# Optimization experiments

Measured on AMD Instinct MI355X. Metric: run time of the kernel, lower is better.

The kernel has to match this reference:

```python
"""One inference step of a 4-layer hybrid decoder trunk (interleaved multi-scale pooling / GLA
mixers, squared-ReLU MLP, DeepNorm post-LayerNorm), run for a prompt group and a sample group
that share the same weights.

Inputs:
  x_prompt  (BATCH, SEQ, D_MODEL)            new sequences, positions 0..SEQ-1
  x_sample  (DEC_BATCH, DEC_SEQ, D_MODEL)    new tokens at positions PAST_LEN..PAST_LEN+DEC_SEQ-1
  state_pool (N_POOL_LAYERS, DEC_BATCH, POOL_CTX, D_MODEL)  last 15 input rows of each pooling layer
  state_gla  (N_GLA_LAYERS, DEC_BATCH, GLA_HEADS, GLA_DK, GLA_DV)  GLA recurrent state per layer/head
  weights (see setup_inputs)
Outputs (tuple):
  y_prompt          (BATCH, SEQ, D_MODEL)
  y_sample          (DEC_BATCH, DEC_SEQ, D_MODEL)
  new_pool_prompt   (N_POOL_LAYERS, BATCH, POOL_CTX, D_MODEL)
  new_gla_prompt    (N_GLA_LAYERS, BATCH, GLA_HEADS, GLA_DK, GLA_DV)
  new_pool_sample   (N_POOL_LAYERS, DEC_BATCH, POOL_CTX, D_MODEL)
  new_gla_sample    (N_GLA_LAYERS, DEC_BATCH, GLA_HEADS, GLA_DK, GLA_DV)
Layer i uses mixer (i mod 2): 0 = causal multi-scale pooling, 1 = gated linear attention.
Each layer: x <- LN(alpha*x + mixer(x)); x <- LN(alpha*x + mlp(x)).
"""
import jax, jax.numpy as jnp
from jax import lax

D_MODEL = 2048
BATCH = 4
SEQ = 2048
DEPTH = 4
DEC_BATCH = 128
DEC_SEQ = 1
PAST_LEN = 16384

N_MIXERS = 2
POOL_WINDOWS = (2, 4, 8, 16)
N_POOL_GROUPS = len(POOL_WINDOWS)
POOL_GROUP = D_MODEL // N_POOL_GROUPS
POOL_CTX = max(POOL_WINDOWS) - 1
GLA_HEADS = 4
GLA_KEY_DIM = D_MODEL // 2
GLA_VAL_DIM = D_MODEL
GLA_DK = GLA_KEY_DIM // GLA_HEADS
GLA_DV = GLA_VAL_DIM // GLA_HEADS
GLA_GATE_RANK = 16
GLA_GATE_TEMP = 16.0
GLA_CHUNK = 16
GLA_IN = 2 * GLA_KEY_DIM + 2 * GLA_VAL_DIM + GLA_GATE_RANK
D_FF = 4 * D_MODEL
LN_EPS = 1e-5
RMS_EPS = 1e-5
DN_ALPHA = (2 * DEPTH) ** 0.25
DN_BETA = (8 * DEPTH) ** -0.25
N_POOL_LAYERS = (DEPTH + 1) // 2
N_GLA_LAYERS = DEPTH // 2


def layer_norm(x, g, b):
    xf = x.astype(jnp.float32)
    mu = jnp.mean(xf, axis=-1, keepdims=True)
    var = jnp.mean(jnp.square(xf - mu), axis=-1, keepdims=True)
    y = (xf - mu) * lax.rsqrt(var + LN_EPS) * g.astype(jnp.float32) + b.astype(jnp.float32)
    return y.astype(x.dtype)


def pool_mixer(x_ctx, x, pos0, w_groups, scale):
    """Causal multi-scale pooling: per channel group, trailing mean over w positions minus the token.
    x_ctx: (B, n_ctx, D) earlier rows (absolute position of x_ctx[:,0] is pos0); x: (B, L, D).
    Returns mixer output (B, L, D) and the last POOL_CTX rows of [x_ctx; x]."""
    n_ctx = x_ctx.shape[1]
    L = x.shape[1]
    xe = jnp.concatenate([x_ctx, x.astype(x_ctx.dtype)], axis=1)
    cs = jnp.cumsum(xe.astype(jnp.float32), axis=1)
    pos = pos0 + n_ctx + jnp.arange(L, dtype=jnp.int32)
    xf = x.astype(jnp.float32)
    outs = []
    for g, w in enumerate(POOL_WINDOWS):
        sl = slice(g * POOL_GROUP, (g + 1) * POOL_GROUP)
        csp = jnp.pad(cs[..., sl], ((0, 0), (w, 0), (0, 0)))
        win = csp[:, n_ctx + w:] - csp[:, n_ctx:n_ctx + L]
        count = jnp.minimum(pos + 1, w).astype(jnp.float32)[None, :, None]
        p = win / count - xf[..., sl]
        outs.append(jnp.einsum('blc,cd->bld', p, w_groups[g].astype(jnp.float32)))
    y = jnp.concatenate(outs, axis=-1) * scale.astype(jnp.float32)
    new_state = xe[:, -POOL_CTX:]
    return y.astype(x.dtype), new_state


def gla_mixer(x, s0, w_in, w_gate_up, gate_bias, norm_w, w_out):
    """Gated linear attention, per-token recurrence S_t = diag(a_t) S_{t-1} + k_t^T v_t, o_t = q_t S_t,
    evaluated in chunks of GLA_CHUNK with exact per-token causality. s0: (B, H, DK, DV)."""
    B, L, _ = x.shape
    K, V = GLA_KEY_DIM, GLA_VAL_DIM
    proj = jnp.einsum('bld,de->ble', x, w_in)
    q, k, v, og, gk_low = jnp.split(proj, [K, 2 * K, 2 * K + V, 2 * K + 2 * V], axis=-1)
    gk = jnp.einsum('blr,rk->blk', gk_low, w_gate_up) + gate_bias
    log_a = jax.nn.log_sigmoid(gk.astype(jnp.float32)) / GLA_GATE_TEMP
    q = q.astype(jnp.float32).reshape(B, L, GLA_HEADS, GLA_DK) * (GLA_DK ** -0.5)
    k = k.astype(jnp.float32).reshape(B, L, GLA_HEADS, GLA_DK)
    v = v.astype(jnp.float32).reshape(B, L, GLA_HEADS, GLA_DV)
    log_a = log_a.reshape(B, L, GLA_HEADS, GLA_DK)
    C = min(GLA_CHUNK, L)
    n_chunks = -(-L // C)
    pad = n_chunks * C - L

    def to_chunks(t):
        t = jnp.pad(t, ((0, 0), (0, pad), (0, 0), (0, 0)))
        t = t.reshape(B, n_chunks, C, GLA_HEADS, t.shape[-1])
        return jnp.transpose(t, (1, 0, 3, 2, 4))

    mask = jnp.tril(jnp.ones((C, C), dtype=bool))[:, :, None]

    def step(S, inp):
        qc, kc, vc, lac = inp
        bcum = jnp.cumsum(lac, axis=2)
        diff = bcum[:, :, :, None, :] - bcum[:, :, None, :, :]
        decay = jnp.exp(jnp.where(mask, diff, -jnp.inf))
        attn = jnp.einsum('bhik,bhjk,bhijk->bhij', qc, kc, decay)
        o = jnp.einsum('bhij,bhjv->bhiv', attn, vc) + \
            jnp.einsum('bhik,bhkv->bhiv', qc * jnp.exp(bcum), S)
        b_last = bcum[:, :, -1:, :]
        S_new = S * jnp.exp(b_last[:, :, 0, :, None]) + \
            jnp.einsum('bhjk,bhjv->bhkv', kc * jnp.exp(b_last - bcum), vc)
        return S_new, o

    S_final, o = lax.scan(step, s0.astype(jnp.float32),
                          (to_chunks(q), to_chunks(k), to_chunks(v), to_chunks(log_a)))
    o = jnp.transpose(o, (1, 0, 3, 2, 4)).reshape(B, n_chunks * C, GLA_HEADS, GLA_DV)[:, :L]
    o = o * lax.rsqrt(jnp.mean(jnp.square(o), axis=-1, keepdims=True) + RMS_EPS) * norm_w.astype(jnp.float32)
    o = o.reshape(B, L, V) * jax.nn.silu(og.astype(jnp.float32))
    y = jnp.einsum('blv,vd->bld', o.astype(x.dtype), w_out)
    return y, S_final.astype(x.dtype)


def sq_relu_mlp(x, w1, b1, w2, b2):
    h = jnp.square(jax.nn.relu(jnp.einsum('bld,df->blf', x, w1) + b1))
    return jnp.einsum('blf,fd->bld', h, w2) + b2


def trunk(x, pool_ctx, gla_init, pos0, pool_w, pool_scale, gla_w_in, gla_w_gate_up, gla_gate_bias,
          gla_norm_w, gla_w_out, ln_mix_g, ln_mix_b, mlp_w1, mlp_b1, mlp_w2, mlp_b2, ln_ffn_g, ln_ffn_b):
    pool_states, gla_states = [], []
    for i in range(DEPTH):
        j = i // N_MIXERS
        if i % N_MIXERS == 0:
            ctx = x[:, :0] if pool_ctx is None else pool_ctx[j]
            h, st = pool_mixer(ctx, x, pos0, pool_w[j], pool_scale[j])
            pool_states.append(st)
        else:
            s0 = (jnp.zeros((x.shape[0], GLA_HEADS, GLA_DK, GLA_DV), jnp.float32)
                  if gla_init is None else gla_init[j])
            h, st = gla_mixer(x, s0, gla_w_in[j], gla_w_gate_up[j], gla_gate_bias[j],
                              gla_norm_w[j], gla_w_out[j])
            gla_states.append(st)
        x = layer_norm(DN_ALPHA * x + h, ln_mix_g[i], ln_mix_b[i])
        x = layer_norm(DN_ALPHA * x + sq_relu_mlp(x, mlp_w1[i], mlp_b1[i], mlp_w2[i], mlp_b2[i]),
                       ln_ffn_g[i], ln_ffn_b[i])
    return x, jnp.stack(pool_states), jnp.stack(gla_states)


def setup_inputs(seed: int = 0) -> dict:
    key = jax.random.key(seed)
    ks = jax.random.split(key, 24)
    f32 = jnp.float32
    nrm = lambda k, shape, s: jax.random.normal(k, shape, f32) * s
    return {
        "x_prompt": nrm(ks[0], (BATCH, SEQ, D_MODEL), 1.0),
        "x_sample": nrm(ks[1], (DEC_BATCH, DEC_SEQ, D_MODEL), 1.0),
        "state_pool": nrm(ks[2], (N_POOL_LAYERS, DEC_BATCH, POOL_CTX, D_MODEL), 1.0),
        "state_gla": nrm(ks[3], (N_GLA_LAYERS, DEC_BATCH, GLA_HEADS, GLA_DK, GLA_DV), 0.5),
        "pool_w": nrm(ks[4], (N_POOL_LAYERS, N_POOL_GROUPS, POOL_GROUP, POOL_GROUP), POOL_GROUP ** -0.5 * DN_BETA),
        "pool_scale": 1.0 + nrm(ks[5], (N_POOL_LAYERS, D_MODEL), 0.1),
        "gla_w_in": nrm(ks[6], (N_GLA_LAYERS, D_MODEL, GLA_IN), D_MODEL ** -0.5),
        "gla_w_gate_up": nrm(ks[7], (N_GLA_LAYERS, GLA_GATE_RANK, GLA_KEY_DIM), GLA_GATE_RANK ** -0.5),
        "gla_gate_bias": nrm(ks[8], (N_GLA_LAYERS, GLA_KEY_DIM), 0.1),
        "gla_norm_w": 1.0 + nrm(ks[9], (N_GLA_LAYERS, GLA_DV), 0.1),
        "gla_w_out": nrm(ks[10], (N_GLA_LAYERS, GLA_VAL_DIM, D_MODEL), GLA_VAL_DIM ** -0.5 * DN_BETA),
        "ln_mix_g": 1.0 + nrm(ks[11], (DEPTH, D_MODEL), 0.1),
        "ln_mix_b": nrm(ks[12], (DEPTH, D_MODEL), 0.02),
        "mlp_w1": nrm(ks[13], (DEPTH, D_MODEL, D_FF), D_MODEL ** -0.5),
        "mlp_b1": nrm(ks[14], (DEPTH, D_FF), 0.02),
        "mlp_w2": nrm(ks[15], (DEPTH, D_FF, D_MODEL), D_FF ** -0.5 * DN_BETA),
        "mlp_b2": nrm(ks[16], (DEPTH, D_MODEL), 0.02),
        "ln_ffn_g": 1.0 + nrm(ks[17], (DEPTH, D_MODEL), 0.1),
        "ln_ffn_b": nrm(ks[18], (DEPTH, D_MODEL), 0.02),
    }


def reference(x_prompt, x_sample, state_pool, state_gla, pool_w, pool_scale, gla_w_in, gla_w_gate_up,
              gla_gate_bias, gla_norm_w, gla_w_out, ln_mix_g, ln_mix_b, mlp_w1, mlp_b1, mlp_w2, mlp_b2,
              ln_ffn_g, ln_ffn_b):
    y_prompt, new_pool_prompt, new_gla_prompt = trunk(
        x_prompt, None, None, 0, pool_w, pool_scale, gla_w_in, gla_w_gate_up, gla_gate_bias,
        gla_norm_w, gla_w_out, ln_mix_g, ln_mix_b, mlp_w1, mlp_b1, mlp_w2, mlp_b2, ln_ffn_g, ln_ffn_b)
    y_sample, new_pool_sample, new_gla_sample = trunk(
        x_sample, state_pool, state_gla, PAST_LEN - POOL_CTX, pool_w, pool_scale, gla_w_in,
        gla_w_gate_up, gla_gate_bias, gla_norm_w, gla_w_out, ln_mix_g, ln_mix_b, mlp_w1, mlp_b1,
        mlp_w2, mlp_b2, ln_ffn_g, ln_ffn_b)
    return (y_prompt, y_sample, new_pool_prompt, new_gla_prompt, new_pool_sample, new_gla_sample)
```

## Files before the change

kernel.hip:

```cpp
#include <hip/hip_runtime.h>
#include <cstdio>
#include <cstdint>

#ifndef MK_N_LAUNCHES
#define MK_N_LAUNCHES 1
#endif

#define GAS __attribute__((address_space(1)))
#define LAS __attribute__((address_space(3)))
typedef unsigned short bf16;
typedef unsigned v4u __attribute__((ext_vector_type(4)));
typedef unsigned v2u __attribute__((ext_vector_type(2)));
typedef float f32x4 __attribute__((ext_vector_type(4)));
typedef float f32x16 __attribute__((ext_vector_type(16)));
typedef short bf16x8 __attribute__((ext_vector_type(8)));

constexpr int D = 2048, MP = 8192, MS = 128, MT = 8320, DFF = 8192, SEQ = 2048, NBAT = 4, NH = 4, DK = 256, DV = 512, KD = 1024;
constexpr int GIN = 6160, NRANK = 16, CH = 64, NCH = 32, PCTX = 15;
constexpr float ALPHA = 1.6817928305074290f;
constexpr float LN_EPS = 1e-5f, RMS_EPS = 1e-5f;
constexpr int NPHASE = 31;
constexpr int NWAVES = 8;

constexpr size_t O_YP = 0, O_YS = 16777216, O_PP = 17039360, O_GP = 17285120, O_PS = 21479424, O_GS = 29343744, O_END = 163561472;

constexpr size_t MiB = 1u << 20;
constexpr size_t WS_CTL = 0, CTL_ZERO_BYTES = 1 * MiB;
constexpr size_t WS_WP = 1 * MiB, WS_WIN = 5 * MiB, WS_WOUT = 54 * MiB, WS_W1 = 70 * MiB, WS_W2 = 198 * MiB;
constexpr size_t WS_X32 = 326 * MiB, WS_XB = 391 * MiB, WS_Y32 = 424 * MiB, WS_PB = 488 * MiB, WS_OB = 521 * MiB, WS_HB = 554 * MiB;
constexpr size_t WS_QK = 684 * MiB, WS_OG = 716 * MiB, WS_VT = 748 * MiB, WS_QT = 780 * MiB, WS_KT = 812 * MiB, WS_ST = 828 * MiB;
// ... 247 lines not shown
__device__ __forceinline__ void tr_item(const float* W, int ldw, int k0, int n0, bf16* WT, int ldk, int drow0, LAS float* scr, int lane) {
    const int lc = lane & 15, lr = lane >> 4;
#pragma unroll 4
    for (int i = 0; i < 16; ++i) {
        const int kk = 4 * i + lr;
        const f32x4 v = *(const f32x4*)(W + (size_t)(k0 + kk) * ldw + n0 + 4 * lc);
        LAS float* s = scr + kk * 65 + 4 * lc;
        s[0] = v[0]; s[1] = v[1]; s[2] = v[2]; s[3] = v[3];
    }
    LDS_WAIT(); asm volatile("" ::: "memory");
    const int c = lane & 7;
#pragma unroll
    for (int j = 0; j < 8; ++j) { const int n = (lane >> 3) + 8 * j; const LAS float* s = scr + (8 * c) * 65 + n;
        v4u o; o.x = cvt_pk_bf16(s[0 * 65], s[1 * 65]); o.y = cvt_pk_bf16(s[2 * 65], s[3 * 65]); o.z = cvt_pk_bf16(s[4 * 65], s[5 * 65]); o.w = cvt_pk_bf16(s[6 * 65], s[7 * 65]);
        *(v4u*)(WT + (size_t)(drow0 + n) * ldk + k0 + 8 * c) = o; }
    LDS_WAIT(); asm volatile("" ::: "memory");
}

struct Ctx { unsigned char* ws; float* out; const float* sgla; };
struct Ptrs {
    const float *state_gla, *pool_scale, *w_gu, *gate_bias, *norm_w, *ln_mix_g, *ln_mix_b, *b1, *b2, *ln_ffn_g, *ln_ffn_b, *WSUM;
    float* out;
    bf16 *WP, *WIN, *WOUT, *W1, *W2, *XB, *PB, *OB, *HB, *QK, *OG, *VT, *QT, *KT, *ST;
    float *X32, *Y32, *DEC, *GKL, *SQKV, *SLAB;
};
__device__ __forceinline__ Ptrs make_ptrs(const Ctx& C) {
    Ptrs P; unsigned char* ws = C.ws; float* par = (float*)(ws + WS_PAR);
    P.state_gla = C.sgla; P.out = C.out;
    P.pool_scale = par + PAR_PSCALE; P.w_gu = par + PAR_WGU; P.gate_bias = par + PAR_GBIAS; P.norm_w = par + PAR_NORMW; P.ln_mix_g = par + PAR_LNMG; P.ln_mix_b = par + PAR_LNMB;
    P.b1 = par + PAR_B1; P.b2 = par + PAR_B2; P.ln_ffn_g = par + PAR_LNFG; P.ln_ffn_b = par + PAR_LNFB; P.WSUM = (const float*)(ws + WS_WSUM);
    P.WP = (bf16*)(ws + WS_WP); P.WIN = (bf16*)(ws + WS_WIN); P.WOUT = (bf16*)(ws + WS_WOUT); P.W1 = (bf16*)(ws + WS_W1); P.W2 = (bf16*)(ws + WS_W2);
    P.XB = (bf16*)(ws + WS_XB); P.PB = (bf16*)(ws + WS_PB); P.OB = (bf16*)(ws + WS_OB); P.HB = (bf16*)(ws + WS_HB);
    P.QK = (bf16*)(ws + WS_QK); P.OG = (bf16*)(ws + WS_OG); P.VT = (bf16*)(ws + WS_VT); P.QT = (bf16*)(ws + WS_QT); P.KT = (bf16*)(ws + WS_KT); P.ST = (bf16*)(ws + WS_ST);
    P.X32 = (float*)(ws + WS_X32); P.Y32 = (float*)(ws + WS_Y32); P.DEC = (float*)(ws + WS_DEC); P.GKL = (float*)(ws + WS_GKL); P.SQKV = (float*)(ws + WS_SQKV); P.SLAB = (float*)(ws + WS_SLAB);
    return P;
}

struct Args { const float* in[19]; float* out; unsigned char* ws; int ph_lo, ph_hi; };
__device__ __forceinline__ void copy_par(const float* src, float* dst, int n, int gtid, int NGT) { for (int e = gtid; e < n; e += NGT) dst[e] = src[e]; }
__device__ __forceinline__ void prologue_phase(const Args& A, LAS unsigned char* lds, int bid, int G) {
    const int tid = fresh_tid(), lane = tid & 63, wave = __builtin_amdgcn_readfirstlane(tid >> 6);
    const int gw = bid * NWAVES + wave, NGW = G * NWAVES, gtid = bid * (NWAVES * 64) + tid, NGT = G * NWAVES * 64;
    unsigned char* ws = A.ws;
    const float *xp = A.in[0], *xs = A.in[1], *state_pool = A.in[2], *pool_w = A.in[4], *w_in = A.in[6], *w_out = A.in[10], *w1 = A.in[13], *w2 = A.in[15];
    bf16 *WP = (bf16*)(ws + WS_WP), *WIN = (bf16*)(ws + WS_WIN), *WOUT = (bf16*)(ws + WS_WOUT), *W1 = (bf16*)(ws + WS_W1), *W2 = (bf16*)(ws + WS_W2);
    LAS float* scr = (LAS float*)(lds + wave * 16640);
    constexpr int T_POOL = 8 * 64, T_IN = 2 * 32 * 96, T_OUT = 2 * 32 * 32, T_1 = 4 * 32 * 128, T_2 = 4 * 128 * 32;
    constexpr int NT = T_POOL + T_IN + T_OUT + T_1 + T_2;
    for (int it = gw; it < NT; it += NGW) {
        int r = it;
        if (r < T_POOL) { const int mtx = r >> 6, t = r & 63, kb = t >> 3, nb = t & 7;
            tr_item(pool_w + (size_t)mtx * 512 * 512, 512, kb * 64, nb * 64, WP + (size_t)mtx * 512 * 512, 512, nb * 64, scr, lane); continue; }
        r -= T_POOL;
        if (r < T_IN) { const int l = r / (32 * 96), t = r % (32 * 96), kb = t / 96, nb = t % 96; const int n0 = nb * 64;
            const int drow = n0 < 2048 ? n0 : (n0 < 4096 ? n0 + 2048 : n0 - 2048);
            tr_item(w_in + (size_t)l * D * GIN, GIN, kb * 64, n0, WIN + (size_t)l * WIN_LAYER, D, drow, scr, lane); continue; }
        r -= T_IN;
        if (r < T_OUT) { const int l = r >> 10, t = r & 1023, kb = t >> 5, nb = t & 31;
            tr_item(w_out + (size_t)l * D * D, D, kb * 64, nb * 64, WOUT + (size_t)l * D * D, D, nb * 64, scr, lane); continue; }
        r -= T_OUT;
        if (r < T_1) { const int l = r >> 12, t = r & 4095, kb = t >> 7, nb = t & 127;
            tr_item(w1 + (size_t)l * D * DFF, DFF, kb * 64, nb * 64, W1 + (size_t)l * D * DFF, D, nb * 64, scr, lane); continue; }
        r -= T_1;
        { const int l = r >> 12, t = r & 4095, kb = t >> 5, nb = t & 31;
            tr_item(w2 + (size_t)l * DFF * D, D, kb * 64, nb * 64, W2 + (size_t)l * DFF * D, DFF, nb * 64, scr, lane); }
    }
    for (int e = gtid; e < 2 * NRANK * D; e += NGT) { const int l = e / (NRANK * D), rem = e % (NRANK * D), n = rem / D, k = rem % D;
        const float v = w_in[(size_t)l * D * GIN + (size_t)k * GIN + 6144 + n];
        WIN[(size_t)l * WIN_LAYER + (size_t)(6144 + n) * D + k] = (bf16)(cvt_pk_bf16(v, 0.f) & 0xffffu); }
    float* X32 = (float*)(ws + WS_X32); bf16* XB = (bf16*)(ws + WS_XB);
    for (int e = gtid; e < MT * D / 4; e += NGT) {
        const size_t o = (size_t)e * 4; const int r = (int)(o / D);
        const f32x4 v = r < MP ? *(const f32x4*)(xp + o) : *(const f32x4*)(xs + (o - (size_t)MP * D));
        *(f32x4*)(X32 + o) = v;
        v2u w; w.x = cvt_pk_bf16(v[0], v[1]); w.y = cvt_pk_bf16(v[2], v[3]); *(v2u*)(XB + o) = w;
    }
    float* par = (float*)(ws + WS_PAR);
    copy_par(A.in[5], par + PAR_PSCALE, 2 * D, gtid, NGT);           copy_par(A.in[7], par + PAR_WGU, 2 * NRANK * KD, gtid, NGT);
    copy_par(A.in[8], par + PAR_GBIAS, 2 * KD, gtid, NGT);           copy_par(A.in[9], par + PAR_NORMW, 2 * DV, gtid, NGT);
    copy_par(A.in[11], par + PAR_LNMG, 4 * D, gtid, NGT);            copy_par(A.in[12], par + PAR_LNMB, 4 * D, gtid, NGT);
    copy_par(A.in[14], par + PAR_B1, 4 * DFF, gtid, NGT);            copy_par(A.in[16], par + PAR_B2, 4 * D, gtid, NGT);
    copy_par(A.in[17], par + PAR_LNFG, 4 * D, gtid, NGT);            copy_par(A.in[18], par + PAR_LNFB, 4 * D, gtid, NGT);
    float* WSUM = (float*)(ws + WS_WSUM);
    for (int e = gtid; e < 2 * MS * (D / 4); e += NGT) {
        const int c = (e % (D / 4)) * 4, js = e / (D / 4);
        const int w = 2 << (c >> 9);
        const float* ctx = state_pool + (size_t)js * PCTX * D + c;
        float* octx = A.out + O_PS + (size_t)js * PCTX * D + c;
        f32x4 s = (f32x4){0.f, 0.f, 0.f, 0.f};
        for (int i = 0; i < PCTX; ++i) { const f32x4 cv = *(const f32x4*)(ctx + (size_t)i * D);
            if (i >= PCTX - (w - 1)) s += cv;
            if (i >= 1) *(f32x4*)(octx + (size_t)(i - 1) * D) = cv; }
        *(f32x4*)(WSUM + (size_t)js * D + c) = s;
    }
}

__device__ __forceinline__ void ln_phase(const Ptrs& P, int nsplit, const float* bias, const float* scale, const float* gam, const float* bet, bool last, int gw, int NGW, int lane) {
    for (int r = gw; r < MT; r += NGW) {
        f32x4 v[8];
        const float* xr = P.X32 + (size_t)r * D;
        if (r < MP) { const float* yr = P.Y32 + (size_t)r * D;
#pragma unroll
            for (int j = 0; j < 8; ++j) v[j] = *(const f32x4*)(yr + 4 * lane + 256 * j);
        } else {
#pragma unroll
            for (int j = 0; j < 8; ++j) v[j] = (f32x4){0.f, 0.f, 0.f, 0.f};
            for (int s = 0; s < nsplit; ++s) { const float* yr = P.SLAB + ((size_t)s * MS + (r - MP)) * D;
#pragma unroll
                for (int j = 0; j < 8; ++j) v[j] += *(const f32x4*)(yr + 4 * lane + 256 * j); }
        }
        float sum = 0.f;
#pragma unroll
        for (int j = 0; j < 8; ++j) { const int c = 4 * lane + 256 * j;
            if (bias) v[j] += *(const f32x4*)(bias + c);
            if (scale) v[j] *= *(const f32x4*)(scale + c);
            v[j] += ALPHA * *(const f32x4*)(xr + c);
            sum += (v[j][0] + v[j][1]) + (v[j][2] + v[j][3]); }
        const float mean = wave_sum(sum) * (1.f / D); float s2 = 0.f;
#pragma unroll
        for (int j = 0; j < 8; ++j) { v[j] = v[j] - mean; s2 += (v[j][0] * v[j][0] + v[j][1] * v[j][1]) + (v[j][2] * v[j][2] + v[j][3] * v[j][3]); }
        const float rstd = 1.0f / sqrtf(wave_sum(s2) * (1.f / D) + LN_EPS);
        float* o32 = last ? (r < MP ? P.out + O_YP + (size_t)r * D : P.out + O_YS + (size_t)(r - MP) * D) : P.X32 + (size_t)r * D;
        bf16* ob = P.XB + (size_t)r * D;
#pragma unroll
        for (int j = 0; j < 8; ++j) { const int c = 4 * lane + 256 * j;
            const f32x4 y = v[j] * rstd * *(const f32x4*)(gam + c) + *(const f32x4*)(bet + c);
            *(f32x4*)(o32 + c) = y;
            if (!last) { v2u w; w.x = cvt_pk_bf16(y[0], y[1]); w.y = cvt_pk_bf16(y[2], y[3]); *(v2u*)(ob + c) = w; } }
    }
}

__device__ __forceinline__ void pool_prep_phase(const Ptrs& P, int j, int bid, int G, int tid) {
    const int c = tid * 4, g = tid >> 7, w = 2 << g;
    const float* X = P.X32;
    for (int blk = bid; blk < MP / 32; blk += G) {
        const int r0 = blk * 32, b = r0 / SEQ, l0 = r0 % SEQ;
        f32x4 s = (f32x4){0.f, 0.f, 0.f, 0.f};
        for (int i = 1; i < w; ++i) { const int l = l0 - i; if (l >= 0) s += *(const f32x4*)(X + (size_t)(b * SEQ + l) * D + c); }
        for (int t = 0; t < 32; ++t) {
            const int l = l0 + t; const size_t ro = (size_t)(r0 + t) * D + c;
            const f32x4 xv = *(const f32x4*)(X + ro);
            s += xv;
            const float inv = 1.0f / (float)(l + 1 < w ? l + 1 : w);
            const f32x4 p = s * inv - xv;
            v2u o; o.x = cvt_pk_bf16(p[0], p[1]); o.y = cvt_pk_bf16(p[2], p[3]); *(v2u*)(P.PB + ro) = o;
            const int lo = l - w + 1; if (lo >= 0) s -= *(const f32x4*)(X + (size_t)(b * SEQ + lo) * D + c);
            if (l >= SEQ - PCTX) *(f32x4*)(P.out + O_PP + ((size_t)(j * NBAT + b) * PCTX + (l - (SEQ - PCTX))) * D + c) = xv;
        }
    }
    for (int sidx = bid; sidx < MS; sidx += G) {
        const size_t ro = (size_t)(MP + sidx) * D + c;
        const f32x4 xv = *(const f32x4*)(X + ro);
        const f32x4 s = xv + *(const f32x4*)(P.WSUM + (size_t)(j * MS + sidx) * D + c);
        *(f32x4*)(P.out + O_PS + ((size_t)(j * MS + sidx) * PCTX + (PCTX - 1)) * D + c) = xv;
        const f32x4 p = s * (1.0f / (float)w) - xv;
        v2u o; o.x = cvt_pk_bf16(p[0], p[1]); o.y = cvt_pk_bf16(p[2], p[3]); *(v2u*)(P.PB + ro) = o;
    }
}

template <int NT, class F>
__device__ __forceinline__ void micro_unit(const bf16* A, int lda, const bf16* Bt, int ldb, int Kc, int wid, int lane, const F& store) {
    const int fr = lane & 15, fq = lane >> 4;
    const bf16* ap = A + (size_t)(wid * 16 + fr) * lda + fq * 8;
    const bf16* bp = Bt + (size_t)fr * ldb + fq * 8;
    f32x4 acc[NT];
#pragma unroll
    for (int n = 0; n < NT; ++n) acc[n] = (f32x4){0.f, 0.f, 0.f, 0.f};
    for (int k = 0; k < Kc; k += 128) {
        bf16x8 a[4], b[4][NT];
#pragma unroll
        for (int kk = 0; kk < 4; ++kk) { a[kk] = *(const bf16x8*)(ap + k + kk * 32);
#pragma unroll
            for (int n = 0; n < NT; ++n) b[kk][n] = *(const bf16x8*)(bp + (size_t)n * 16 * ldb + k + kk * 32); }
#pragma unroll
        for (int kk = 0; kk < 4; ++kk)
#pragma unroll
            for (int n = 0; n < NT; ++n) acc[n] = __builtin_amdgcn_mfma_f32_16x16x32_bf16(b[kk][n], a[kk], acc[n], 0, 0, 0);
    }
#pragma unroll
    for (int n = 0; n < NT; ++n) store(wid * 16 + fr, n * 16 + 4 * fq, acc[n]);
}

__device__ __forceinline__ void gla_prep_item(const Ptrs& P, int j, int item, LAS unsigned char* lds, int tid) {
    const int h = item & 3, c = (item >> 2) & 31, b = item >> 7;
    const int k = tid & 255, half = tid >> 8, col = h * DK + k;
    const int t0 = b * SEQ + c * CH + half * 32;
    LAS float* tot = (LAS float*)lds;
    float wg[NRANK];
#pragma unroll
    for (int r = 0; r < NRANK; ++r) wg[r] = P.w_gu[(size_t)j * NRANK * KD + (size_t)r * KD + col];
    const float gb = P.gate_bias[(size_t)j * KD + col];
    float bc[32]; float run = 0.f;
#pragma unroll
    for (int t = 0; t < 32; ++t) {
        const float* gl = P.GKL + (size_t)(t0 + t) * NRANK;
        float gsum = gb;
#pragma unroll
        for (int r = 0; r < NRANK; ++r) gsum += gl[r] * wg[r];
        run += logsigmoidf(gsum) * (1.0f / 16.0f);
        bc[t] = run;
    }
    tot[half * 256 + k] = run;
    LDS_WAIT(); __syncthreads();
// ... 195 lines not shown
    }
    __syncthreads();
}

__global__ void __launch_bounds__(NWAVES * 64, 2) mk_fwd(Args args) {
    extern __shared__ __attribute__((aligned(16))) unsigned char lds_raw[];
    LAS unsigned char* lds = (LAS unsigned char*)lds_raw;
    const int G = gridDim.x, bid = blockIdx.x;
    Ctx C; C.ws = args.ws; C.out = args.out; C.sgla = args.in[3];
    const int lo = args.ph_lo, hi = args.ph_hi;
#define IN(k) (lo <= (k) && (k) < hi)
#if MK_N_LAUNCHES == 1
    volatile LAS unsigned* MISC = (volatile LAS unsigned*)(lds + MISC_OFF);
    if (threadIdx.x < 64) MISC[threadIdx.x] = 0u;
    __syncthreads();
    XcdBarrier bar = xcd_barrier_post((unsigned*)(args.ws + WS_CTL) + CW_BAR, MISC + 8);
#define SEAM(k) do { if (IN(k) && IN((k) + 1)) xcd_barrier(bar); } while (0)
#else
#define SEAM(k) do { } while (0)
#endif
#define PH_IDS const int tid = fresh_tid(), lane = tid & 63, wave = __builtin_amdgcn_readfirstlane(tid >> 6); (void)lane; (void)wave; const Ptrs P = make_ptrs(C)
#define PH_GW const int gw = bid * NWAVES + wave, NGW = G * NWAVES

    if (IN(0)) { prologue_phase(args, lds, bid, G); }
    SEAM(0);

    for (int layer = 0; layer < 4; ++layer) {
        const int jj = layer >> 1;
        const int pb = 1 + jj * 15 + (layer & 1) * 6;
        int pm;
        if ((layer & 1) == 0) {
            if (IN(pb)) { PH_IDS; pool_prep_phase(P, jj, bid, G, tid); }
            SEAM(pb);
            if (IN(pb + 1)) { PH_IDS;
                pg8::Gemm g{P.PB, P.WP + (size_t)jj * 4 * 512 * 512, D, 512, 512, 1, 512 * 2};
                pg8::StaticOrder S; S.init(MP, D, G, bid);
                pg8::EpiF32 E{P.Y32, D};
                pg8::gemm_phase<pg8::EpiF32, pg8::StaticOrder, true>(lds, g, S, E);
                for (int u = bid; u < 64; u += G) {
                    const int gidx = u >> 4, ct = u & 15;
                    float* slab = P.SLAB + gidx * 512 + ct * 32;
                    micro_unit<2>(P.PB + (size_t)MP * D + gidx * 512, D, P.WP + ((size_t)(jj * 4 + gidx) * 512 + ct * 32) * 512, 512, 512, wave, lane,
                        [=](int r, int cc, const f32x4& v) { *(f32x4*)(slab + (size_t)r * D + cc) = v; });
                }
            }
            SEAM(pb + 1);
            if (IN(pb + 2)) { PH_IDS; PH_GW; ln_phase(P, 1, nullptr, P.pool_scale + (size_t)jj * D, P.ln_mix_g + (size_t)layer * D, P.ln_mix_b + (size_t)layer * D, false, gw, NGW, lane); }
            SEAM(pb + 2);
            pm = pb + 3;
        } else {
            if (IN(pb)) { PH_IDS;
                const bf16* win = P.WIN + (size_t)jj * WIN_LAYER;
                {
                    pg8::Gemm g{P.XB, win, D, D, D, 0, 0};
                    pg8::StaticOrder S; S.init(MP, 4096, G, bid);
                    pg8::EpiBf16<0> E{P.QK, D, nullptr, 2048, (size_t)(WS_OG - WS_QK) / 2};
                    pg8::gemm_phase<pg8::EpiBf16<0>, pg8::StaticOrder, true>(lds, g, S, E);
                }
                {
                    pg8::Gemm g{win + (size_t)4096 * D, P.XB, D, D, D, 0, 0};
                    pg8::StaticOrder S; S.init(2048, MP, G, bid);
                    pg8::EpiBf16<0> E{P.VT, MP, nullptr, 0, 0};
                    pg8::gemm_phase<pg8::EpiBf16<0>, pg8::StaticOrder, true>(lds, g, S, E);
                }
                for (int u = bid; u < 192 + 65; u += G) {
                    if (u < 192) {
                        float* o = P.SQKV + u * 32;
                        micro_unit<2>(P.XB + (size_t)MP * D, D, win + (size_t)u * 32 * D, D, D, wave, lane,
                            [=](int r, int cc, const f32x4& v) { *(f32x4*)(o + (size_t)r * 6144 + cc) = v; });
                    } else {
                        const int rb = u - 192;
                        float* o = P.GKL + (size_t)rb * 128 * NRANK;
                        micro_unit<1>(P.XB + (size_t)rb * 128 * D, D, win + (size_t)6144 * D, D, D, wave, lane,
                            [=](int r, int cc, const f32x4& v) { *(f32x4*)(o + (size_t)r * NRANK + cc) = v; });
                    }
                }
            }
            SEAM(pb);
            if (IN(pb + 1)) { PH_IDS;
                for (int it = bid; it < 512; it += G) gla_prep_item(P, jj, it, lds, tid);
                for (int it = bid; it < 512; it += G) gla_decode_item(P, jj, it, lds, tid);
            }
            SEAM(pb + 1);
            if (IN(pb + 2)) { PH_IDS; for (int u = bid; u < 256; u += G) gla_scan_item(P, jj, u, wave, lane); }
            SEAM(pb + 2);
            if (IN(pb + 3)) { PH_IDS; for (int it = bid; it < 512; it += G) gla_out_item(P, jj, it, lds, wave, lane); }
            SEAM(pb + 3);
            if (IN(pb + 4)) { PH_IDS;
                pg8::Gemm g{P.OB, P.WOUT + (size_t)jj * D * D, D, D, D, 0, 0};
                pg8::StaticOrder S; S.init(MP, D, G, bid);
                pg8::EpiF32 E{P.Y32, D};
                pg8::gemm_phase<pg8::EpiF32, pg8::StaticOrder, true>(lds, g, S, E);
                for (int u = bid; u < 256; u += G) {
                    const int ct = u & 63, ks = u >> 6;
                    float* slab = P.SLAB + (size_t)ks * MS * D + ct * 32;
                    micro_unit<2>(P.OB + (size_t)MP * D + ks * 512, D, P.WOUT + (size_t)jj * D * D + (size_t)ct * 32 * D + ks * 512, D, 512, wave, lane,
                        [=](int r, int cc, const f32x4& v) { *(f32x4*)(slab + (size_t)r * D + cc) = v; });
                }
            }
            SEAM(pb + 4);
            if (IN(pb + 5)) { PH_IDS; PH_GW; ln_phase(P, 4, nullptr, nullptr, P.ln_mix_g + (size_t)layer * D, P.ln_mix_b + (size_t)layer * D, false, gw, NGW, lane); }
            SEAM(pb + 5);
            pm = pb + 6;
        }
        if (IN(pm)) { PH_IDS;
            const bf16* w1 = P.W1 + (size_t)layer * D * DFF; const float* b1 = P.b1 + (size_t)layer * DFF;
            pg8::Gemm g{P.XB, w1, D, D, D, 0, 0};
            pg8::StaticOrder S; S.init(MP, DFF, G, bid);
            pg8::EpiBf16<1> E{P.HB, DFF, b1, 0, 0};
            pg8::gemm_phase<pg8::EpiBf16<1>, pg8::StaticOrder, true>(lds, g, S, E);
            for (int u = bid; u < 256; u += G) {
                bf16* o = P.HB + (size_t)MP * DFF + u * 32; const float* bb = b1 + u * 32;
                micro_unit<2>(P.XB + (size_t)MP * D, D, w1 + (size_t)u * 32 * D, D, D, wave, lane,
                    [=](int r, int cc, const f32x4& v) { const f32x4 bv = *(const f32x4*)(bb + cc); float y[4];
#pragma unroll
                        for (int e = 0; e < 4; ++e) { const float a = fmaxf(v[e] + bv[e], 0.f); y[e] = a * a; }
                        v2u w; w.x = cvt_pk_bf16(y[0], y[1]); w.y = cvt_pk_bf16(y[2], y[3]); *(v2u*)(o + (size_t)r * DFF + cc) = w; });
            }
        }
        SEAM(pm);
        if (IN(pm + 1)) { PH_IDS;
            const bf16* w2 = P.W2 + (size_t)layer * DFF * D;
            pg8::Gemm g{P.HB, w2, DFF, DFF, DFF, 0, 0};
            pg8::StaticOrder S; S.init(MP, D, G, bid);
            pg8::EpiF32 E{P.Y32, D};
            pg8::gemm_phase<pg8::EpiF32, pg8::StaticOrder, true>(lds, g, S, E);
            for (int u = bid; u < 256; u += G) {
                const int ct = u & 63, ks = u >> 6;
                float* slab = P.SLAB + (size_t)ks * MS * D + ct * 32;
                micro_unit<2>(P.HB + (size_t)MP * DFF + ks * 2048, DFF, w2 + (size_t)ct * 32 * DFF + ks * 2048, DFF, 2048, wave, lane,
                    [=](int r, int cc, const f32x4& v) { *(f32x4*)(slab + (size_t)r * D + cc) = v; });
            }
        }
        SEAM(pm + 1);
        if (IN(pm + 2)) { PH_IDS; PH_GW; ln_phase(P, 4, P.b2 + (size_t)layer * D, nullptr, P.ln_ffn_g + (size_t)layer * D, P.ln_ffn_b + (size_t)layer * D, layer == 3, gw, NGW, lane); }
        if (layer < 3) SEAM(pm + 2);
    }
#undef IN
#undef SEAM
}

extern "C" void kernel_launch(void* const* d_in, const int* in_sizes, int n_in, void* d_out, int out_size, void* d_ws, size_t ws_size, hipStream_t stream) {
    static int grid = 0;
    if (grid == 0) {
        if (n_in != 19 || (size_t)out_size != O_END || ws_size < WS_END) { fprintf(stderr, "kernel_launch: unexpected shapes: n_in %d out %d ws %zu\n", n_in, out_size, ws_size); grid = -1; return; }
        int dev = 0, cus = 0, per_cu = 0;
        if (hipGetDevice(&dev) != hipSuccess || hipDeviceGetAttribute(&cus, hipDeviceAttributeMultiprocessorCount, dev) != hipSuccess) { grid = -1; return; }
        if (hipFuncSetAttribute((const void*)mk_fwd, hipFuncAttributeMaxDynamicSharedMemorySize, LDS_BYTES) != hipSuccess) { fprintf(stderr, "kernel_launch: hipFuncSetAttribute failed\n"); grid = -1; return; }
        if (hipOccupancyMaxActiveBlocksPerMultiprocessor(&per_cu, (const void*)mk_fwd, NWAVES * 64, LDS_BYTES) != hipSuccess || per_cu < 1)
            fprintf(stderr, "kernel_launch: occupancy query reports %d workgroups per CU\n", per_cu);
        (void)hipGetLastError();
        grid = cus;
    }
// ... 14 lines not shown
```

Measured before the change: 4.432 ms.

## Drop fp32 residual buffers, use bf16 GEMM outputs, restructure decode micro-GEMM

The fp32 X32/Y32 residual and GEMM-output buffers are replaced with bf16: GEMM epilogues write bf16 and LayerNorm reads the residual from the bf16 activation copy. The aim is to cut global memory traffic in the LN, pooling and epilogue phases. The decode micro-GEMM now splits K across all 8 waves, each covering all 128 rows, and reduces partial sums through LDS, which adds barriers. Pool-state outputs for layer 0 move into the prologue, and repeat-count macros (set to 1) are added for per-phase timing. Keeping the residual in bf16 loses precision relative to the fp32 reference.

```diff
diff --git a/kernel.hip b/kernel.hip
--- a/kernel.hip
+++ b/kernel.hip
@@ -6,6 +6,13 @@
 #define MK_N_LAUNCHES 1
 #endif
 
+#define RP_PRO 1
+#define RP_POOL 1
+#define RP_MLP 1
+#define RP_GLAGEMM 1
+#define RP_GLAMIX 1
+#define RP_MICRO 1
+#define RP_DEC 1
 #define GAS __attribute__((address_space(1)))
 #define LAS __attribute__((address_space(3)))
 typedef unsigned short bf16;
@@ -299,7 +306,8 @@
     const float *state_gla, *pool_scale, *w_gu, *gate_bias, *norm_w, *ln_mix_g, *ln_mix_b, *b1, *b2, *ln_ffn_g, *ln_ffn_b, *WSUM;
     float* out;
     bf16 *WP, *WIN, *WOUT, *W1, *W2, *XB, *PB, *OB, *HB, *QK, *OG, *VT, *QT, *KT, *ST;
-    float *X32, *Y32, *DEC, *GKL, *SQKV, *SLAB;
+    bf16* YB;
+    float *DEC, *GKL, *SQKV, *SLAB;
 };
 __device__ __forceinline__ Ptrs make_ptrs(const Ctx& C) {
     Ptrs P; unsigned char* ws = C.ws; float* par = (float*)(ws + WS_PAR);
@@ -309,7 +317,7 @@
     P.WP = (bf16*)(ws + WS_WP); P.WIN = (bf16*)(ws + WS_WIN); P.WOUT = (bf16*)(ws + WS_WOUT); P.W1 = (bf16*)(ws + WS_W1); P.W2 = (bf16*)(ws + WS_W2);
     P.XB = (bf16*)(ws + WS_XB); P.PB = (bf16*)(ws + WS_PB); P.OB = (bf16*)(ws + WS_OB); P.HB = (bf16*)(ws + WS_HB);
     P.QK = (bf16*)(ws + WS_QK); P.OG = (bf16*)(ws + WS_OG); P.VT = (bf16*)(ws + WS_VT); P.QT = (bf16*)(ws + WS_QT); P.KT = (bf16*)(ws + WS_KT); P.ST = (bf16*)(ws + WS_ST);
-    P.X32 = (float*)(ws + WS_X32); P.Y32 = (float*)(ws + WS_Y32); P.DEC = (float*)(ws + WS_DEC); P.GKL = (float*)(ws + WS_GKL); P.SQKV = (float*)(ws + WS_SQKV); P.SLAB = (float*)(ws + WS_SLAB);
+    P.YB = (bf16*)(ws + WS_Y32); P.DEC = (float*)(ws + WS_DEC); P.GKL = (float*)(ws + WS_GKL); P.SQKV = (float*)(ws + WS_SQKV); P.SLAB = (float*)(ws + WS_SLAB);
     return P;
 }
 
@@ -345,12 +353,13 @@
     for (int e = gtid; e < 2 * NRANK * D; e += NGT) { const int l = e / (NRANK * D), rem = e % (NRANK * D), n = rem / D, k = rem % D;
         const float v = w_in[(size_t)l * D * GIN + (size_t)k * GIN + 6144 + n];
         WIN[(size_t)l * WIN_LAYER + (size_t)(6144 + n) * D + k] = (bf16)(cvt_pk_bf16(v, 0.f) & 0xffffu); }
-    float* X32 = (float*)(ws + WS_X32); bf16* XB = (bf16*)(ws + WS_XB);
+    bf16* XB = (bf16*)(ws + WS_XB);
     for (int e = gtid; e < MT * D / 4; e += NGT) {
-        const size_t o = (size_t)e * 4; const int r = (int)(o / D);
+        const size_t o = (size_t)e * 4; const int r = (int)(o / D), c = (int)(o % D);
         const f32x4 v = r < MP ? *(const f32x4*)(xp + o) : *(const f32x4*)(xs + (o - (size_t)MP * D));
-        *(f32x4*)(X32 + o) = v;
         v2u w; w.x = cvt_pk_bf16(v[0], v[1]); w.y = cvt_pk_bf16(v[2], v[3]); *(v2u*)(XB + o) = w;
+        if (r < MP) { const int b = r / SEQ, l = r % SEQ; if (l >= SEQ - PCTX) *(f32x4*)(A.out + O_PP + ((size_t)b * PCTX + (l - (SEQ - PCTX))) * D + c) = v; }
+        else *(f32x4*)(A.out + O_PS + ((size_t)(r - MP) * PCTX + (PCTX - 1)) * D + c) = v;
     }
     float* par = (float*)(ws + WS_PAR);
     copy_par(A.in[5], par + PAR_PSCALE, 2 * D, gtid, NGT);           copy_par(A.in[7], par + PAR_WGU, 2 * NRANK * KD, gtid, NGT);
@@ -372,90 +381,142 @@
     }
 }
 
+__device__ __forceinline__ void unpack8(const v4u w, float (&f)[8]) {
+    f[0] = __uint_as_float(w.x << 16); f[1] = __uint_as_float(w.x & 0xffff0000u); f[2] = __uint_as_float(w.y << 16); f[3] = __uint_as_float(w.y & 0xffff0000u);
+    f[4] = __uint_as_float(w.z << 16); f[5] = __uint_as_float(w.z & 0xffff0000u); f[6] = __uint_as_float(w.w << 16); f[7] = __uint_as_float(w.w & 0xffff0000u);
+}
 __device__ __forceinline__ void ln_phase(const Ptrs& P, int nsplit, const float* bias, const float* scale, const float* gam, const float* bet, bool last, int gw, int NGW, int lane) {
     for (int r = gw; r < MT; r += NGW) {
-        f32x4 v[8];
-        const float* xr = P.X32 + (size_t)r * D;
-        if (r < MP) { const float* yr = P.Y32 + (size_t)r * D;
-#pragma unroll
-            for (int j = 0; j < 8; ++j) v[j] = *(const f32x4*)(yr + 4 * lane + 256 * j);
+        float v[4][8];
+        const bf16* xr = P.XB + (size_t)r * D;
+        if (r < MP) { const bf16* yr = P.YB + (size_t)r * D;
+#pragma unroll
+            for (int j = 0; j < 4; ++j) unpack8(*(const v4u*)(yr + 8 * lane + 512 * j), v[j]);
         } else {
 #pragma unroll
-            for (int j = 0; j < 8; ++j) v[j] = (f32x4){0.f, 0.f, 0.f, 0.f};
+            for (int j = 0; j < 4; ++j)
+#pragma unroll
+                for (int e = 0; e < 8; ++e) v[j][e] = 0.f;
             for (int s = 0; s < nsplit; ++s) { const float* yr = P.SLAB + ((size_t)s * MS + (r - MP)) * D;
 #pragma unroll
-                for (int j = 0; j < 8; ++j) v[j] += *(const f32x4*)(yr + 4 * lane + 256 * j); }
+                for (int j = 0; j < 4; ++j) { const f32x4 a = *(const f32x4*)(yr + 8 * lane + 512 * j), b = *(const f32x4*)(yr + 8 * lane + 512 * j + 4);
+#pragma unroll
+                    for (int e = 0; e < 4; ++e) { v[j][e] += a[e]; v[j][4 + e] += b[e]; } } }
         }
         float sum = 0.f;
 #pragma unroll
-        for (int j = 0; j < 8; ++j) { const int c = 4 * lane + 256 * j;
-            if (bias) v[j] += *(const f32x4*)(bias + c);
-            if (scale) v[j] *= *(const f32x4*)(scale + c);
-            v[j] += ALPHA * *(const f32x4*)(xr + c);
-            sum += (v[j][0] + v[j][1]) + (v[j][2] + v[j][3]); }
+        for (int j = 0; j < 4; ++j) { const int c = 8 * lane + 512 * j;
+            float xv[8]; unpack8(*(const v4u*)(xr + c), xv);
+            if (bias) { const f32x4 a = *(const f32x4*)(bias + c), b = *(const f32x4*)(bias + c + 4);
+#pragma unroll
+                for (int e = 0; e < 4; ++e) { v[j][e] += a[e]; v[j][4 + e] += b[e]; } }
+            if (scale) { const f32x4 a = *(const f32x4*)(scale + c), b = *(const f32x4*)(scale + c + 4);
+#pragma unroll
+                for (int e = 0; e < 4; ++e) { v[j][e] *= a[e]; v[j][4 + e] *= b[e]; } }
+#pragma unroll
+            for (int e = 0; e < 8; ++e) { v[j][e] += ALPHA * xv[e]; sum += v[j][e]; } }
         const float mean = wave_sum(sum) * (1.f / D); float s2 = 0.f;
 #pragma unroll
-        for (int j = 0; j < 8; ++j) { v[j] = v[j] - mean; s2 += (v[j][0] * v[j][0] + v[j][1] * v[j][1]) + (v[j][2] * v[j][2] + v[j][3] * v[j][3]); }
+        for (int j = 0; j < 4; ++j)
+#pragma unroll
+            for (int e = 0; e < 8; ++e) { v[j][e] -= mean; s2 += v[j][e] * v[j][e]; }
         const float rstd = 1.0f / sqrtf(wave_sum(s2) * (1.f / D) + LN_EPS);
-        float* o32 = last ? (r < MP ? P.out + O_YP + (size_t)r * D : P.out + O_YS + (size_t)(r - MP) * D) : P.X32 + (size_t)r * D;
+        float* o32 = r < MP ? P.out + O_YP + (size_t)r * D : P.out + O_YS + (size_t)(r - MP) * D;
         bf16* ob = P.XB + (size_t)r * D;
 #pragma unroll
-        for (int j = 0; j < 8; ++j) { const int c = 4 * lane + 256 * j;
-            const f32x4 y = v[j] * rstd * *(const f32x4*)(gam + c) + *(const f32x4*)(bet + c);
-            *(f32x4*)(o32 + c) = y;
-            if (!last) { v2u w; w.x = cvt_pk_bf16(y[0], y[1]); w.y = cvt_pk_bf16(y[2], y[3]); *(v2u*)(ob + c) = w; } }
-    }
-}
-
+        for (int j = 0; j < 4; ++j) { const int c = 8 * lane + 512 * j;
+            const f32x4 ga = *(const f32x4*)(gam + c), gb = *(const f32x4*)(gam + c + 4), ba = *(const f32x4*)(bet + c), bb = *(const f32x4*)(bet + c + 4);
+            float y[8];
+#pragma unroll
+            for (int e = 0; e < 4; ++e) { y[e] = v[j][e] * rstd * ga[e] + ba[e]; y[4 + e] = v[j][4 + e] * rstd * gb[e] + bb[e]; }
+            if (last) { *(f32x4*)(o32 + c) = (f32x4){y[0], y[1], y[2], y[3]}; *(f32x4*)(o32 + c + 4) = (f32x4){y[4], y[5], y[6], y[7]}; }
+            else { v4u w; w.x = cvt_pk_bf16(y[0], y[1]); w.y = cvt_pk_bf16(y[2], y[3]); w.z = cvt_pk_bf16(y[4], y[5]); w.w = cvt_pk_bf16(y[6], y[7]); *(v4u*)(ob + c) = w; } }
+    }
+}
+
+__device__ __forceinline__ f32x4 ld4bf(const bf16* p) { const v2u w = *(const v2u*)p; return (f32x4){__uint_as_float(w.x << 16), __uint_as_float(w.x & 0xffff0000u), __uint_as_float(w.y << 16), __uint_as_float(w.y & 0xffff0000u)}; }
 __device__ __forceinline__ void pool_prep_phase(const Ptrs& P, int j, int bid, int G, int tid) {
     const int c = tid * 4, g = tid >> 7, w = 2 << g;
-    const float* X = P.X32;
+    const bf16* X = P.XB;
     for (int blk = bid; blk < MP / 32; blk += G) {
         const int r0 = blk * 32, b = r0 / SEQ, l0 = r0 % SEQ;
         f32x4 s = (f32x4){0.f, 0.f, 0.f, 0.f};
-        for (int i = 1; i < w; ++i) { const int l = l0 - i; if (l >= 0) s += *(const f32x4*)(X + (size_t)(b * SEQ + l) * D + c); }
+        for (int i = 1; i < w; ++i) { const int l = l0 - i; if (l >= 0) s += ld4bf(X + (size_t)(b * SEQ + l) * D + c); }
         for (int t = 0; t < 32; ++t) {
             const int l = l0 + t; const size_t ro = (size_t)(r0 + t) * D + c;
-            const f32x4 xv = *(const f32x4*)(X + ro);
+            const f32x4 xv = ld4bf(X + ro);
             s += xv;
             const float inv = 1.0f / (float)(l + 1 < w ? l + 1 : w);
             const f32x4 p = s * inv - xv;
             v2u o; o.x = cvt_pk_bf16(p[0], p[1]); o.y = cvt_pk_bf16(p[2], p[3]); *(v2u*)(P.PB + ro) = o;
-            const int lo = l - w + 1; if (lo >= 0) s -= *(const f32x4*)(X + (size_t)(b * SEQ + lo) * D + c);
-            if (l >= SEQ - PCTX) *(f32x4*)(P.out + O_PP + ((size_t)(j * NBAT + b) * PCTX + (l - (SEQ - PCTX))) * D + c) = xv;
+            const int lo = l - w + 1; if (lo >= 0) s -= ld4bf(X + (size_t)(b * SEQ + lo) * D + c);
+            if (j > 0 && l >= SEQ - PCTX) *(f32x4*)(P.out + O_PP + ((size_t)(j * NBAT + b) * PCTX + (l - (SEQ - PCTX))) * D + c) = xv;
         }
     }
     for (int sidx = bid; sidx < MS; sidx += G) {
         const size_t ro = (size_t)(MP + sidx) * D + c;
-        const f32x4 xv = *(const f32x4*)(X + ro);
+        const f32x4 xv = ld4bf(X + ro);
         const f32x4 s = xv + *(const f32x4*)(P.WSUM + (size_t)(j * MS + sidx) * D + c);
-        *(f32x4*)(P.out + O_PS + ((size_t)(j * MS + sidx) * PCTX + (PCTX - 1)) * D + c) = xv;
+        if (j > 0) *(f32x4*)(P.out + O_PS + ((size_t)(j * MS + sidx) * PCTX + (PCTX - 1)) * D + c) = xv;
         const f32x4 p = s * (1.0f / (float)w) - xv;
         v2u o; o.x = cvt_pk_bf16(p[0], p[1]); o.y = cvt_pk_bf16(p[2], p[3]); *(v2u*)(P.PB + ro) = o;
     }
 }
 
 template <int NT, class F>
-__device__ __forceinline__ void micro_unit(const bf16* A, int lda, const bf16* Bt, int ldb, int Kc, int wid, int lane, const F& store) {
-    const int fr = lane & 15, fq = lane >> 4;
-    const bf16* ap = A + (size_t)(wid * 16 + fr) * lda + fq * 8;
-    const bf16* bp = Bt + (size_t)fr * ldb + fq * 8;
-    f32x4 acc[NT];
-#pragma unroll
-    for (int n = 0; n < NT; ++n) acc[n] = (f32x4){0.f, 0.f, 0.f, 0.f};
-    for (int k = 0; k < Kc; k += 128) {
-        bf16x8 a[4], b[4][NT];
-#pragma unroll
-        for (int kk = 0; kk < 4; ++kk) { a[kk] = *(const bf16x8*)(ap + k + kk * 32);
-#pragma unroll
-            for (int n = 0; n < NT; ++n) b[kk][n] = *(const bf16x8*)(bp + (size_t)n * 16 * ldb + k + kk * 32); }
-#pragma unroll
-        for (int kk = 0; kk < 4; ++kk)
-#pragma unroll
-            for (int n = 0; n < NT; ++n) acc[n] = __builtin_amdgcn_mfma_f32_16x16x32_bf16(b[kk][n], a[kk], acc[n], 0, 0, 0);
-    }
-#pragma unroll
-    for (int n = 0; n < NT; ++n) store(wid * 16 + fr, n * 16 + 4 * fq, acc[n]);
+__device__ __forceinline__ void micro_unit(const bf16* A, int lda, const bf16* Bt, int ldb, int Kc, LAS unsigned char* lds, int tid, int wid, int lane, const F& store) {
+    constexpr int PITCH = 16 * NT + 4, WSZ = 128 * PITCH;
+    const int fr = lane & 15, fq = lane >> 4, kw = Kc >> 3;
+    const bf16* ap = A + (size_t)fr * lda + wid * kw + fq * 8;
+    const bf16* bp = Bt + (size_t)fr * ldb + wid * kw + fq * 8;
+    f32x4 acc[8][NT];
+#pragma unroll
+    for (int m = 0; m < 8; ++m)
+#pragma unroll
+        for (int n = 0; n < NT; ++n) acc[m][n] = (f32x4){0.f, 0.f, 0.f, 0.f};
+    for (int k = 0; k < kw; k += 64) {
+        bf16x8 a[2][8], b[2][NT];
+#pragma unroll
+        for (int kk = 0; kk < 2; ++kk) {
+#pragma unroll
+            for (int m = 0; m < 8; ++m) a[kk][m] = *(const bf16x8*)(ap + (size_t)(16 * m) * lda + k + kk * 32);
+#pragma unroll
+            for (int n = 0; n < NT; ++n) b[kk][n] = *(const bf16x8*)(bp + (size_t)(16 * n) * ldb + k + kk * 32); }
+#pragma unroll
+        for (int kk = 0; kk < 2; ++kk)
+#pragma unroll
+            for (int m = 0; m < 8; ++m)
+#pragma unroll
+                for (int n = 0; n < NT; ++n) acc[m][n] = __builtin_amdgcn_mfma_f32_16x16x32_bf16(b[kk][n], a[kk][m], acc[m][n], 0, 0, 0);
+    }
+    LAS float* part = (LAS float*)lds + (wid & 3) * WSZ + fr * PITCH + 4 * fq;
+    if (wid >= 4) {
+#pragma unroll
+        for (int m = 0; m < 8; ++m)
+#pragma unroll
+            for (int n = 0; n < NT; ++n) *(LAS f32x4*)(part + 16 * m * PITCH + 16 * n) = acc[m][n];
+    }
+    LDS_WAIT(); __syncthreads();
+    if (wid < 4) {
+#pragma unroll
+        for (int m = 0; m < 8; ++m)
+#pragma unroll
+            for (int n = 0; n < NT; ++n) { acc[m][n] += *(LAS f32x4*)(part + 16 * m * PITCH + 16 * n); }
+    }
+    LDS_WAIT(); __syncthreads();
+    if (wid < 4) {
+#pragma unroll
+        for (int m = 0; m < 8; ++m)
+#pragma unroll
+            for (int n = 0; n < NT; ++n) *(LAS f32x4*)(part + 16 * m * PITCH + 16 * n) = acc[m][n];
+    }
+    LDS_WAIT(); __syncthreads();
+#pragma unroll
+    for (int i = 0; i < NT; ++i) { const int idx = tid + 512 * i, row = idx / (4 * NT), c4 = (idx % (4 * NT)) * 4;
+        const LAS float* q = (const LAS float*)lds + row * PITCH + c4;
+        const f32x4 sum = (*(const LAS f32x4*)q + *(const LAS f32x4*)(q + WSZ)) + (*(const LAS f32x4*)(q + 2 * WSZ) + *(const LAS f32x4*)(q + 3 * WSZ));
+        store(row, c4, sum); }
+    __syncthreads();
 }
 
 __device__ __forceinline__ void gla_prep_item(const Ptrs& P, int j, int item, LAS unsigned char* lds, int tid) {
@@ -697,7 +758,7 @@
 #define PH_IDS const int tid = fresh_tid(), lane = tid & 63, wave = __builtin_amdgcn_readfirstlane(tid >> 6); (void)lane; (void)wave; const Ptrs P = make_ptrs(C)
 #define PH_GW const int gw = bid * NWAVES + wave, NGW = G * NWAVES
 
-    if (IN(0)) { prologue_phase(args, lds, bid, G); }
+    if (IN(0)) { for (int rp = 0; rp < RP_PRO; ++rp) prologue_phase(args, lds, bid, G); }
     SEAM(0);
 
     for (int layer = 0; layer < 4; ++layer) {
@@ -705,17 +766,17 @@
         const int pb = 1 + jj * 15 + (layer & 1) * 6;
         int pm;
         if ((layer & 1) == 0) {
-            if (IN(pb)) { PH_IDS; pool_prep_phase(P, jj, bid, G, tid); }
+            if (IN(pb)) { PH_IDS; for (int rp = 0; rp < RP_POOL; ++rp) pool_prep_phase(P, jj, bid, G, tid); }
             SEAM(pb);
             if (IN(pb + 1)) { PH_IDS;
                 pg8::Gemm g{P.PB, P.WP + (size_t)jj * 4 * 512 * 512, D, 512, 512, 1, 512 * 2};
                 pg8::StaticOrder S; S.init(MP, D, G, bid);
-                pg8::EpiF32 E{P.Y32, D};
-                pg8::gemm_phase<pg8::EpiF32, pg8::StaticOrder, true>(lds, g, S, E);
-                for (int u = bid; u < 64; u += G) {
+                pg8::EpiBf16<0> E{P.YB, D, nullptr, 0, 0};
+                for (int rp = 0; rp < RP_POOL; ++rp) pg8::gemm_phase<pg8::EpiBf16<0>, pg8::StaticOrder, true>(lds, g, S, E);
+                for (int rp = 0; rp < RP_MICRO; ++rp) for (int u = bid; u < 64; u += G) {
                     const int gidx = u >> 4, ct = u & 15;
                     float* slab = P.SLAB + gidx * 512 + ct * 32;
-                    micro_unit<2>(P.PB + (size_t)MP * D + gidx * 512, D, P.WP + ((size_t)(jj * 4 + gidx) * 512 + ct * 32) * 512, 512, 512, wave, lane,
+                    micro_unit<2>(P.PB + (size_t)MP * D + gidx * 512, D, P.WP + ((size_t)(jj * 4 + gidx) * 512 + ct * 32) * 512, 512, 512, lds, tid, wave, lane,
                         [=](int r, int cc, const f32x4& v) { *(f32x4*)(slab + (size_t)r * D + cc) = v; });
                 }
             }
@@ -730,46 +791,46 @@
                     pg8::Gemm g{P.XB, win, D, D, D, 0, 0};
                     pg8::StaticOrder S; S.init(MP, 4096, G, bid);
                     pg8::EpiBf16<0> E{P.QK, D, nullptr, 2048, (size_t)(WS_OG - WS_QK) / 2};
-                    pg8::gemm_phase<pg8::EpiBf16<0>, pg8::StaticOrder, true>(lds, g, S, E);
+                    for (int rp = 0; rp < RP_GLAGEMM; ++rp) pg8::gemm_phase<pg8::EpiBf16<0>, pg8::StaticOrder, true>(lds, g, S, E);
                 }
                 {
                     pg8::Gemm g{win + (size_t)4096 * D, P.XB, D, D, D, 0, 0};
                     pg8::StaticOrder S; S.init(2048, MP, G, bid);
                     pg8::EpiBf16<0> E{P.VT, MP, nullptr, 0, 0};
-                    pg8::gemm_phase<pg8::EpiBf16<0>, pg8::StaticOrder, true>(lds, g, S, E);
+                    for (int rp = 0; rp < RP_GLAGEMM; ++rp) pg8::gemm_phase<pg8::EpiBf16<0>, pg8::StaticOrder, true>(lds, g, S, E);
                 }
-                for (int u = bid; u < 192 + 65; u += G) {
+                for (int rp = 0; rp < RP_MICRO; ++rp) for (int u = bid; u < 192 + 65; u += G) {
                     if (u < 192) {
                         float* o = P.SQKV + u * 32;
-                        micro_unit<2>(P.XB + (size_t)MP * D, D, win + (size_t)u * 32 * D, D, D, wave, lane,
+                        micro_unit<2>(P.XB + (size_t)MP * D, D, win + (size_t)u * 32 * D, D, D, lds, tid, wave, lane,
                             [=](int r, int cc, const f32x4& v) { *(f32x4*)(o + (size_t)r * 6144 + cc) = v; });
                     } else {
                         const int rb = u - 192;
                         float* o = P.GKL + (size_t)rb * 128 * NRANK;
-                        micro_unit<1>(P.XB + (size_t)rb * 128 * D, D, win + (size_t)6144 * D, D, D, wave, lane,
+                        micro_unit<1>(P.XB + (size_t)rb * 128 * D, D, win + (size_t)6144 * D, D, D, lds, tid, wave, lane,
                             [=](int r, int cc, const f32x4& v) { *(f32x4*)(o + (size_t)r * NRANK + cc) = v; });
                     }
                 }
             }
             SEAM(pb);
             if (IN(pb + 1)) { PH_IDS;
-                for (int it = bid; it < 512; it += G) gla_prep_item(P, jj, it, lds, tid);
-                for (int it = bid; it < 512; it += G) gla_decode_item(P, jj, it, lds, tid);
+                for (int rp = 0; rp < RP_GLAMIX; ++rp) for (int it = bid; it < 512; it += G) gla_prep_item(P, jj, it, lds, tid);
+                for (int rp = 0; rp < RP_DEC; ++rp) for (int it = bid; it < 512; it += G) gla_decode_item(P, jj, it, lds, tid);
             }
             SEAM(pb + 1);
-            if (IN(pb + 2)) { PH_IDS; for (int u = bid; u < 256; u += G) gla_scan_item(P, jj, u, wave, lane); }
+            if (IN(pb + 2)) { PH_IDS; for (int rp = 0; rp < RP_GLAMIX; ++rp) for (int u = bid; u < 256; u += G) gla_scan_item(P, jj, u, wave, lane); }
             SEAM(pb + 2);
-            if (IN(pb + 3)) { PH_IDS; for (int it = bid; it < 512; it += G) gla_out_item(P, jj, it, lds, wave, lane); }
+            if (IN(pb + 3)) { PH_IDS; for (int rp = 0; rp < RP_GLAMIX; ++rp) for (int it = bid; it < 512; it += G) gla_out_item(P, jj, it, lds, wave, lane); }
             SEAM(pb + 3);
             if (IN(pb + 4)) { PH_IDS;
                 pg8::Gemm g{P.OB, P.WOUT + (size_t)jj * D * D, D, D, D, 0, 0};
                 pg8::StaticOrder S; S.init(MP, D, G, bid);
-                pg8::EpiF32 E{P.Y32, D};
-                pg8::gemm_phase<pg8::EpiF32, pg8::StaticOrder, true>(lds, g, S, E);
-                for (int u = bid; u < 256; u += G) {
+                pg8::EpiBf16<0> E{P.YB, D, nullptr, 0, 0};
+                for (int rp = 0; rp < RP_GLAGEMM; ++rp) pg8::gemm_phase<pg8::EpiBf16<0>, pg8::StaticOrder, true>(lds, g, S, E);
+                for (int rp = 0; rp < RP_MICRO; ++rp) for (int u = bid; u < 256; u += G) {
                     const int ct = u & 63, ks = u >> 6;
                     float* slab = P.SLAB + (size_t)ks * MS * D + ct * 32;
-                    micro_unit<2>(P.OB + (size_t)MP * D + ks * 512, D, P.WOUT + (size_t)jj * D * D + (size_t)ct * 32 * D + ks * 512, D, 512, wave, lane,
+                    micro_unit<2>(P.OB + (size_t)MP * D + ks * 512, D, P.WOUT + (size_t)jj * D * D + (size_t)ct * 32 * D + ks * 512, D, 512, lds, tid, wave, lane,
                         [=](int r, int cc, const f32x4& v) { *(f32x4*)(slab + (size_t)r * D + cc) = v; });
                 }
             }
@@ -783,10 +844,10 @@
             pg8::Gemm g{P.XB, w1, D, D, D, 0, 0};
             pg8::StaticOrder S; S.init(MP, DFF, G, bid);
             pg8::EpiBf16<1> E{P.HB, DFF, b1, 0, 0};
-            pg8::gemm_phase<pg8::EpiBf16<1>, pg8::StaticOrder, true>(lds, g, S, E);
-            for (int u = bid; u < 256; u += G) {
+            for (int rp = 0; rp < RP_MLP; ++rp) pg8::gemm_phase<pg8::EpiBf16<1>, pg8::StaticOrder, true>(lds, g, S, E);
+            for (int rp = 0; rp < RP_MICRO; ++rp) for (int u = bid; u < 256; u += G) {
                 bf16* o = P.HB + (size_t)MP * DFF + u * 32; const float* bb = b1 + u * 32;
-                micro_unit<2>(P.XB + (size_t)MP * D, D, w1 + (size_t)u * 32 * D, D, D, wave, lane,
+                micro_unit<2>(P.XB + (size_t)MP * D, D, w1 + (size_t)u * 32 * D, D, D, lds, tid, wave, lane,
                     [=](int r, int cc, const f32x4& v) { const f32x4 bv = *(const f32x4*)(bb + cc); float y[4];
 #pragma unroll
                         for (int e = 0; e < 4; ++e) { const float a = fmaxf(v[e] + bv[e], 0.f); y[e] = a * a; }
@@ -798,12 +859,12 @@
             const bf16* w2 = P.W2 + (size_t)layer * DFF * D;
             pg8::Gemm g{P.HB, w2, DFF, DFF, DFF, 0, 0};
             pg8::StaticOrder S; S.init(MP, D, G, bid);
-            pg8::EpiF32 E{P.Y32, D};
-            pg8::gemm_phase<pg8::EpiF32, pg8::StaticOrder, true>(lds, g, S, E);
-            for (int u = bid; u < 256; u += G) {
+            pg8::EpiBf16<0> E{P.YB, D, nullptr, 0, 0};
+            for (int rp = 0; rp < RP_MLP; ++rp) pg8::gemm_phase<pg8::EpiBf16<0>, pg8::StaticOrder, true>(lds, g, S, E);
+            for (int rp = 0; rp < RP_MICRO; ++rp) for (int u = bid; u < 256; u += G) {
                 const int ct = u & 63, ks = u >> 6;
                 float* slab = P.SLAB + (size_t)ks * MS * D + ct * 32;
-                micro_unit<2>(P.HB + (size_t)MP * DFF + ks * 2048, DFF, w2 + (size_t)ct * 32 * DFF + ks * 2048, DFF, 2048, wave, lane,
+                micro_unit<2>(P.HB + (size_t)MP * DFF + ks * 2048, DFF, w2 + (size_t)ct * 32 * DFF + ks * 2048, DFF, 2048, lds, tid, wave, lane,
                     [=](int r, int cc, const f32x4& v) { *(f32x4*)(slab + (size_t)r * D + cc) = v; });
             }
         }
```

Result: faster. 3.901 ms (-12.0%).
